# Performance work log

Hardware: AMD Instinct MI355X
Metric: run time of the kernel (lower is better)

## Reference

```python
"""Hybrid streaming-encoder trunk: DEPTH post-norm (DeepNorm) layers with parallel head groups.

Each layer: one combined input projection of the residual stream x (B, S, D) is partitioned into
  - differential-attention heads (q, k, v; NoPE; block-causal chunk mask),
  - multi-scale causal pooling channel groups (windows 2/4/8/16, mean minus token, per-group linear, per-channel scale),
  - RG-LRU channels (recurrent branch: causal depthwise conv width 4 -> RG-LRU; gate branch: GeLU),
 group outputs are concatenated and passed through one output projection; then
 x <- LayerNorm(alpha * x + mixer(x)); x <- LayerNorm(alpha * x + ffn(x)), with a dense SwiGLU on even layers
 and a top-2-of-8 expert SwiGLU on odd layers.
Input x: (BATCH, SEQ, D_MODEL) float32. Output: (BATCH, SEQ, D_MODEL).
"""
import math
import jax, jax.numpy as jnp
from jax import lax

D_MODEL = 1024
BATCH = 8
SEQ = 2048
DEPTH = 4

CHUNK = 64
Q_BLOCK = 128

ATTN_HEADS = 4
ATTN_WIDTH = D_MODEL // 2
ATTN_HEAD_DIM = ATTN_WIDTH // (2 * ATTN_HEADS)

POOL_WINDOWS = (2, 4, 8, 16)
POOL_GROUPS = len(POOL_WINDOWS)
POOL_WIDTH = D_MODEL // 4
POOL_GROUP_DIM = POOL_WIDTH // POOL_GROUPS

LRU_WIDTH = D_MODEL // 4
LRU_BLOCKS = 4
LRU_BLOCK_DIM = LRU_WIDTH // LRU_BLOCKS
LRU_C = 8.0
CONV_WIDTH = 4

MIX_WIDTH = ATTN_WIDTH + POOL_WIDTH + LRU_WIDTH
IN_WIDTH = 3 * ATTN_WIDTH + POOL_WIDTH + 2 * LRU_WIDTH
IN_SPLITS = (ATTN_WIDTH, 2 * ATTN_WIDTH, 3 * ATTN_WIDTH,
             3 * ATTN_WIDTH + POOL_WIDTH, 3 * ATTN_WIDTH + POOL_WIDTH + LRU_WIDTH)

D_FF = ((8 * D_MODEL // 3 + 127) // 128) * 128
N_EXPERTS = 8
TOP_K = 2
MOE_BLOCK = 256

LN_EPS = 1e-5
HEAD_NORM_EPS = 1e-5


def _layer_norm(x, g, b):
    xf = x.astype(jnp.float32)
    mu = jnp.mean(xf, axis=-1, keepdims=True)
    var = jnp.mean(jnp.square(xf - mu), axis=-1, keepdims=True)
    return ((xf - mu) * lax.rsqrt(var + LN_EPS) * g + b).astype(x.dtype)


def _diff_attention(q, k, v, lam, subln_g, lambda_init):
    B, S = q.shape[0], q.shape[1]
    scale = ATTN_HEAD_DIM ** -0.5
    outs = []
    for blk in range(S // Q_BLOCK):
        q0 = blk * Q_BLOCK
        k_end = q0 + Q_BLOCK
        qb = q[:, q0:k_end]
        kb = k[:, :k_end]
        vb = v[:, :k_end]
        s = jnp.einsum('bqhmd,bkhmd->bhmqk', qb, kb).astype(jnp.float32) * scale
        q_chunk = (q0 + jnp.arange(Q_BLOCK)) // CHUNK
        k_chunk = jnp.arange(k_end) // CHUNK
        mask = k_chunk[None, :] <= q_chunk[:, None]
        s = jnp.where(mask, s, -jnp.inf)
        p = jax.nn.softmax(s, axis=-1)
        p_diff = p[:, :, 0] - lam * p[:, :, 1]
        outs.append(jnp.einsum('bhqk,bkhe->bqhe', p_diff.astype(v.dtype), vb))
    o = jnp.concatenate(outs, axis=1).astype(jnp.float32)
    o = o * lax.rsqrt(jnp.mean(jnp.square(o), axis=-1, keepdims=True) + HEAD_NORM_EPS)
    o = o * subln_g * (1.0 - lambda_init)
    return o.reshape(B, S, ATTN_WIDTH).astype(v.dtype)


def _pool_mixer(u, pool_w, pool_scale):
    B, S, _ = u.shape
    ug = u.reshape(B, S, POOL_GROUPS, POOL_GROUP_DIM)
    c = jnp.cumsum(ug.astype(jnp.float32), axis=1)
    c = jnp.pad(c, ((0, 0), (1, 0), (0, 0), (0, 0)))
    t = jnp.arange(S)
    win = jnp.array(POOL_WINDOWS, dtype=jnp.int32)
    lo = jnp.maximum(t[:, None] + 1 - win[None, :], 0)
    grp = jnp.arange(POOL_GROUPS)
    window_sum = c[:, 1:] - c[:, lo, grp]
    count = (t[:, None] + 1 - lo).astype(jnp.float32)
    pooled = window_sum / count[None, :, :, None] - ug.astype(jnp.float32)
    y = jnp.einsum('bsgc,gcd->bsgd', pooled.astype(u.dtype), pool_w)
    return y.reshape(B, S, POOL_WIDTH) * pool_scale


def _linear_combine(left, right):
    a_l, b_l = left
    a_r, b_r = right
    return a_l * a_r, a_r * b_l + b_r


def _rglru_mixer(xr, xg, conv_w, conv_b, w_a, b_a, w_i, b_i, lam):
    B, S, W = xr.shape
    xp = jnp.pad(xr, ((0, 0), (CONV_WIDTH - 1, 0), (0, 0)))
    xc = conv_b + xp[:, 0:S] * conv_w[0]
    for j in range(1, CONV_WIDTH):
        xc = xc + xp[:, j:j + S] * conv_w[j]
    xb = xc.reshape(B, S, LRU_BLOCKS, LRU_BLOCK_DIM)
    r = jax.nn.sigmoid((jnp.einsum('bshc,hcd->bshd', xb, w_a).reshape(B, S, W) + b_a).astype(jnp.float32))
    i = jax.nn.sigmoid((jnp.einsum('bshc,hcd->bshd', xb, w_i).reshape(B, S, W) + b_i).astype(jnp.float32))
    log_a = -LRU_C * r * jax.nn.softplus(-lam.astype(jnp.float32))
    a = jnp.exp(log_a)
    bterm = jnp.sqrt(-jnp.expm1(2.0 * log_a)) * (i * xc.astype(jnp.float32))
    _, h = lax.associative_scan(_linear_combine, (a, bterm), axis=1)
    return h.astype(xr.dtype) * jax.nn.gelu(xg)


def _swiglu(x, w_gate, w_up, w_down):
    return (jax.nn.silu(x @ w_gate) * (x @ w_up)) @ w_down


def _moe_swiglu(x, w_router, w_gate, w_up, w_down):
    B, S, D = x.shape
    xt = x.reshape(-1, D)
    T = xt.shape[0]
    P = T * TOP_K
    logits = (xt @ w_router).astype(jnp.float32)
    top_logit, top_e = lax.top_k(logits, TOP_K)
    gate = jax.nn.softmax(top_logit, axis=-1)
    flat_e = top_e.reshape(-1)
    order = jnp.argsort(flat_e)
    e_sorted = flat_e[order]
    tok = order // TOP_K
    sizes = jnp.bincount(flat_e, length=N_EXPERTS)
    padded = (sizes + MOE_BLOCK - 1) // MOE_BLOCK * MOE_BLOCK
    start = jnp.cumsum(sizes) - sizes
    pstart = jnp.cumsum(padded) - padded
    dest = pstart[e_sorted] + jnp.arange(P) - start[e_sorted]
    n_blocks = -(-P // MOE_BLOCK) + N_EXPERTS
    rows = jnp.zeros((n_blocks * MOE_BLOCK, D), x.dtype).at[dest].set(xt[tok])
    block_start = jnp.arange(n_blocks) * MOE_BLOCK
    block_e = jnp.minimum(jnp.sum(jnp.cumsum(padded)[None, :] <= block_start[:, None], axis=1), N_EXPERTS - 1)

    def expert_block(args):
        xb, e = args
        return _swiglu(xb, w_gate[e], w_up[e], w_down[e])

    ys = lax.map(expert_block, (rows.reshape(n_blocks, MOE_BLOCK, D), block_e)).reshape(-1, D)
    contrib = ys[dest] * gate.reshape(-1)[order][:, None].astype(x.dtype)
    return jnp.zeros_like(xt).at[tok].add(contrib).reshape(B, S, D)


def setup_inputs(seed: int = 0) -> dict:
    key = jax.random.key(seed)
    ks = iter(jax.random.split(key, 32))
    n_dense = (DEPTH + 1) // 2
    n_moe = DEPTH // 2
    beta = (8.0 * DEPTH) ** -0.25
    f32 = jnp.float32

    def nrm(shape, fan_in, scale=1.0):
        return jax.random.normal(next(ks), shape, f32) * (scale * fan_in ** -0.5)

    def noise(shape, s):
        return jax.random.normal(next(ks), shape, f32) * s

    x = jax.random.normal(next(ks), (BATCH, SEQ, D_MODEL), f32)
    col_scale = jnp.concatenate([
        jnp.ones((2 * ATTN_WIDTH,), f32),
        jnp.full((ATTN_WIDTH + POOL_WIDTH + LRU_WIDTH,), beta, f32),
        jnp.ones((LRU_WIDTH,), f32)])
    w_in = nrm((DEPTH, D_MODEL, IN_WIDTH), D_MODEL) * col_scale
    w_out = nrm((DEPTH, MIX_WIDTH, D_MODEL), MIX_WIDTH, beta)
    attn_lambda = noise((DEPTH, 4, ATTN_HEAD_DIM), 0.1)
    attn_subln_g = 1.0 + noise((DEPTH, 2 * ATTN_HEAD_DIM), 0.02)
    pool_w = nrm((DEPTH, POOL_GROUPS, POOL_GROUP_DIM, POOL_GROUP_DIM), POOL_GROUP_DIM)
    pool_scale = 1.0 + noise((DEPTH, POOL_WIDTH), 0.02)
    conv_w = nrm((DEPTH, CONV_WIDTH, LRU_WIDTH), CONV_WIDTH)
    conv_b = noise((DEPTH, LRU_WIDTH), 0.02)
    lru_wa = nrm((DEPTH, LRU_BLOCKS, LRU_BLOCK_DIM, LRU_BLOCK_DIM), LRU_BLOCK_DIM)
    lru_ba = noise((DEPTH, LRU_WIDTH), 0.02)
    lru_wi = nrm((DEPTH, LRU_BLOCKS, LRU_BLOCK_DIM, LRU_BLOCK_DIM), LRU_BLOCK_DIM)
    lru_bi = noise((DEPTH, LRU_WIDTH), 0.02)
    a_c = jax.random.uniform(next(ks), (DEPTH, LRU_WIDTH), f32, 0.9, 0.999)
    a0 = a_c ** (1.0 / LRU_C)
    lru_lambda = jnp.log(a0) - jnp.log1p(-a0)
    ln1_g = 1.0 + noise((DEPTH, D_MODEL), 0.02)
    ln1_b = noise((DEPTH, D_MODEL), 0.02)
    ln2_g = 1.0 + noise((DEPTH, D_MODEL), 0.02)
    ln2_b = noise((DEPTH, D_MODEL), 0.02)
    ffn_w_gate = nrm((n_dense, D_MODEL, D_FF), D_MODEL, beta)
    ffn_w_up = nrm((n_dense, D_MODEL, D_FF), D_MODEL, beta)
    ffn_w_down = nrm((n_dense, D_FF, D_MODEL), D_FF, beta)
    router_w = nrm((n_moe, D_MODEL, N_EXPERTS), D_MODEL)
    moe_w_gate = nrm((n_moe, N_EXPERTS, D_MODEL, D_FF), D_MODEL, beta)
    moe_w_up = nrm((n_moe, N_EXPERTS, D_MODEL, D_FF), D_MODEL, beta)
    moe_w_down = nrm((n_moe, N_EXPERTS, D_FF, D_MODEL), D_FF, beta)
    return {'x': x, 'w_in': w_in, 'w_out': w_out, 'attn_lambda': attn_lambda,
            'attn_subln_g': attn_subln_g, 'pool_w': pool_w, 'pool_scale': pool_scale,
            'conv_w': conv_w, 'conv_b': conv_b, 'lru_wa': lru_wa, 'lru_ba': lru_ba,
            'lru_wi': lru_wi, 'lru_bi': lru_bi, 'lru_lambda': lru_lambda,
            'ln1_g': ln1_g, 'ln1_b': ln1_b, 'ln2_g': ln2_g, 'ln2_b': ln2_b,
            'ffn_w_gate': ffn_w_gate, 'ffn_w_up': ffn_w_up, 'ffn_w_down': ffn_w_down,
            'router_w': router_w, 'moe_w_gate': moe_w_gate, 'moe_w_up': moe_w_up,
            'moe_w_down': moe_w_down}


def reference(x, w_in, w_out, attn_lambda, attn_subln_g, pool_w, pool_scale,
              conv_w, conv_b, lru_wa, lru_ba, lru_wi, lru_bi, lru_lambda,
              ln1_g, ln1_b, ln2_g, ln2_b, ffn_w_gate, ffn_w_up, ffn_w_down,
              router_w, moe_w_gate, moe_w_up, moe_w_down):
    alpha = (2.0 * DEPTH) ** 0.25
    B, S, _ = x.shape
    for l in range(DEPTH):
        h = x @ w_in[l]
        q, k, v, u, xr, xg = jnp.split(h, IN_SPLITS, axis=-1)
        q = q.reshape(B, S, ATTN_HEADS, 2, ATTN_HEAD_DIM)
        k = k.reshape(B, S, ATTN_HEADS, 2, ATTN_HEAD_DIM)
        v = v.reshape(B, S, ATTN_HEADS, 2 * ATTN_HEAD_DIM)
        lambda_init = 0.8 - 0.6 * math.exp(-0.3 * l)
        lv = attn_lambda[l].astype(jnp.float32)
        lam = jnp.exp(jnp.sum(lv[0] * lv[1])) - jnp.exp(jnp.sum(lv[2] * lv[3])) + lambda_init
        y_attn = _diff_attention(q, k, v, lam, attn_subln_g[l], lambda_init)
        y_pool = _pool_mixer(u, pool_w[l], pool_scale[l])
        y_lru = _rglru_mixer(xr, xg, conv_w[l], conv_b[l], lru_wa[l], lru_ba[l],
                             lru_wi[l], lru_bi[l], lru_lambda[l])
        mix = jnp.concatenate([y_attn, y_pool, y_lru], axis=-1) @ w_out[l]
        x = _layer_norm(alpha * x + mix, ln1_g[l], ln1_b[l])
        if l % 2 == 0:
            f = _swiglu(x, ffn_w_gate[l // 2], ffn_w_up[l // 2], ffn_w_down[l // 2])
        else:
            f = _moe_swiglu(x, router_w[l // 2], moe_w_gate[l // 2], moe_w_up[l // 2], moe_w_down[l // 2])
        x = _layer_norm(alpha * x + f, ln2_g[l], ln2_b[l])
    return x
```

## Files before the change

kernel.hip:

```cpp
#include <hip/hip_runtime.h>
#include <hip/hip_cooperative_groups.h>
#include <cstdio>
#include <cstdint>
#include <cmath>
namespace cg = cooperative_groups;
namespace pg8 {
#define PG8_LAS __attribute__((address_space(3)))
typedef unsigned short bf16_t;
typedef short bf16x8 __attribute__((ext_vector_type(8)));
typedef float f32x4 __attribute__((ext_vector_type(4)));
typedef unsigned u32x4 __attribute__((ext_vector_type(4)));
constexpr int BM = 256, BK = 64, HALF = 128, HTB = HALF * BK * 2  , STAGE_BYTES = 8 * HTB, NXCD = 8, WGM = 8;

__host__ __device__ __forceinline__ int lds_byte(int r, int c) { const int st = (r >> 4) * 2 + (c >> 5), rr = r & 15, cc = c & 31, ob = rr * 64 + cc * 2; return st * 1024 + (ob ^ (((ob >> 9) & 1) << 5)); }
__host__ __device__ __forceinline__ void stage_rc(int b, int& R, int& C) { const int st = b / 1024, sb = b % 1024, swz = sb ^ (((sb >> 9) & 1) << 5); R = (st >> 1) * 16 + swz / 64; C = (st & 1) * 32 + (swz % 64) / 2; }
__host__ __device__ __forceinline__ int perm32(int rho) { const int n = rho >> 4, i = rho & 15; return 8 * (i >> 2) + 4 * n + (i & 3); }

struct Unit { int pm, pn, kz; };
struct Gemm { const bf16_t* A; const bf16_t* Bt; int M, N, K, ld; };

struct StaticOrder {
    int nM, nN, nwg, G, c;
    __host__ __device__ void init(int M, int N, int G_, int c_) { nM = M / BM; nN = N / BM; nwg = nM * nN; G = G_; c = c_; }
    __host__ __device__ bool next(int i, Unit& u) const {
// ... 133 lines not shown
__device__ __forceinline__ float silu_f(float x) { return x * __builtin_amdgcn_rcpf(1.0f + __expf(-x)); }
struct EpiStore {
    static constexpr bool PERM = true, AFTER_DRAIN = false;
    bf16_t* O; int ldc; int ntn;
    __device__ __forceinline__ void operator()(const f32x4 (&acc)[2][2][4][2], const Unit& u, int wr, int wc, int fr, int fq) const {
        const int row0 = u.pm * BM + wr * 64 + fr; const int col0 = (u.pn % ntn) * BM + wc * 32 + 8 * fq;
#pragma unroll
        for (int ai = 0; ai < 2; ++ai)
#pragma unroll
            for (int m = 0; m < 4; ++m) { bf16_t* rowp = O + (size_t)(row0 + ai * HALF + m * 16) * ldc + col0;
#pragma unroll
                for (int bj = 0; bj < 2; ++bj) { const f32x4 v0 = acc[ai][bj][m][0], v1 = acc[ai][bj][m][1];
                    u32x4 w; w.x = cvt_pk_bf16(v0[0], v0[1]); w.y = cvt_pk_bf16(v0[2], v0[3]); w.z = cvt_pk_bf16(v1[0], v1[1]); w.w = cvt_pk_bf16(v1[2], v1[3]);
                    *(u32x4*)(rowp + bj * HALF) = w; } }
    }
};
struct EpiSwiglu {
    static constexpr bool PERM = true, AFTER_DRAIN = false;
    bf16_t* O; int ldc; int ntn;
    __device__ __forceinline__ void operator()(const f32x4 (&acc)[2][2][4][2], const Unit& u, int wr, int wc, int fr, int fq) const {
        const int row0 = u.pm * BM + wr * 64 + fr; const int col0 = (u.pn % ntn) * HALF + wc * 32 + 8 * fq;
#pragma unroll
        for (int ai = 0; ai < 2; ++ai)
#pragma unroll
            for (int m = 0; m < 4; ++m) { bf16_t* rowp = O + (size_t)(row0 + ai * HALF + m * 16) * ldc + col0;
                const f32x4 g0 = acc[ai][0][m][0], g1 = acc[ai][0][m][1], u0 = acc[ai][1][m][0], u1 = acc[ai][1][m][1];
                u32x4 w;
                w.x = cvt_pk_bf16(silu_f(g0[0]) * u0[0], silu_f(g0[1]) * u0[1]); w.y = cvt_pk_bf16(silu_f(g0[2]) * u0[2], silu_f(g0[3]) * u0[3]);
                w.z = cvt_pk_bf16(silu_f(g1[0]) * u1[0], silu_f(g1[1]) * u1[1]); w.w = cvt_pk_bf16(silu_f(g1[2]) * u1[2], silu_f(g1[3]) * u1[3]);
                *(u32x4*)rowp = w; asm volatile("" ::: "memory"); }
    }
};
struct MoeOrder {
    StaticOrder so; int nN; int pe0, pe1, pe2, pe3, pe4, pe5, pe6, pe7;
    __device__ __forceinline__ bool next(int i, Unit& u) const {
        Unit t; if (!so.next(i, t)) return false;
        const int pm = t.pm;
        int e = (pe0 <= pm) + (pe1 <= pm) + (pe2 <= pm) + (pe3 <= pm) + (pe4 <= pm) + (pe5 <= pm) + (pe6 <= pm) + (pe7 <= pm);
        e = e > 7 ? 7 : e;
        u.pm = pm; u.pn = e * nN + t.pn; u.kz = 0; return true;
    }
    __device__ __forceinline__ void a_ready(const Unit&) const {}
    __device__ __forceinline__ void done(const Unit&) const {}
};
struct TailOrder {
    int nunits, ns, kslice, G, c, pm0, nNt, pn0, nNe; int pe0, pe1, pe2, pe3, pe4, pe5, pe6, pe7;
    __device__ __forceinline__ bool next(int i, Unit& u) const {
        const long L = (long)i * G + c; if (L >= (long)nunits * ns) return false;
        const int unit = (int)(L / ns), sl = (int)(L - (long)unit * ns);
        const int pm = pm0 + unit / nNt, pl = unit % nNt;
        int e = 0;
        if (nNe > 0) { e = (pe0 <= pm) + (pe1 <= pm) + (pe2 <= pm) + (pe3 <= pm) + (pe4 <= pm) + (pe5 <= pm) + (pe6 <= pm) + (pe7 <= pm); e = e > 7 ? 7 : e; }
        u.pm = pm; u.pn = pn0 + e * nNe + pl; u.kz = sl * kslice; return true;
    }
    __device__ __forceinline__ void a_ready(const Unit&) const {}
    __device__ __forceinline__ void done(const Unit&) const {}
};
struct EpiSlab {
    static constexpr bool PERM = false, AFTER_DRAIN = false;
    float* slab; size_t slab_stride; int ldc, pm0, pn0, ntn, kslice;
    __device__ __forceinline__ void operator()(const f32x4 (&acc)[2][2][4][2], const Unit& u, int wr, int wc, int fr, int fq) const {
        float* out = slab + (size_t)(u.kz / kslice) * slab_stride;
        const int row0 = (u.pm - pm0) * BM + wr * 64 + fr; const int col0 = ((u.pn - pn0) % ntn) * BM + wc * 32 + 4 * fq;
#pragma unroll
        for (int ai = 0; ai < 2; ++ai)
#pragma unroll
            for (int m = 0; m < 4; ++m) { const size_t off = (size_t)(row0 + ai * HALF + m * 16) * ldc + col0;
#pragma unroll
                for (int bj = 0; bj < 2; ++bj)
#pragma unroll
                    for (int n = 0; n < 2; ++n) *(f32x4*)(out + off + bj * HALF + n * 16) = acc[ai][bj][m][n]; }
    }
};
}

constexpr int NB = 8, SEQ = 2048, DM = 1024, TT = NB * SEQ, INW = 2304, FF = 2816, NEXP = 8, DEPTH = 4;
constexpr int MOE_MAXBLK = (2 * TT) / 256 + NEXP;
constexpr float LN_EPS = 1e-5f;
constexpr int NWAVES = 8, NTHR = 512;
constexpr size_t MiB = 1u << 20;
constexpr size_t WS_CTL = 0, CTL_BYTES = 256 * 1024;
constexpr size_t WS_AGG = 512 * 1024;
constexpr size_t WS_WIN = 1 * MiB;
constexpr size_t WS_TOK = 5 * MiB + 512 * 1024;
constexpr size_t WS_WOUT = 6 * MiB;
constexpr size_t WS_WGU = 8 * MiB;
constexpr size_t WS_WD = 96 * MiB;
constexpr size_t WS_X = 140 * MiB;
constexpr size_t WS_XB = 204 * MiB;
constexpr size_t WS_H = 236 * MiB;
constexpr size_t WS_MIX = 308 * MiB;
constexpr size_t WS_HID = 340 * MiB;
constexpr size_t WS_ROWS = 527 * MiB;
constexpr size_t WS_SLAB = 595 * MiB;
constexpr size_t WS_END = 683 * MiB;
constexpr int CW_CNT = 0;
constexpr int CW_FLAG = 1024;
constexpr int CW_BAR = 4096;

constexpr int LDS_BYTES = 147456;
// ... 66 lines not shown
    const float* fd = moe ? p.in[I_MD] + (size_t)(l >> 1) * NEXP * esz : p.in[I_FD] + (size_t)(l >> 1) * esz;
    for (int it = gw; it < nitems; it += NGW) {
        int r = it;
        if (r < I_IN) { transpose_item(win, DM, INW, WIN, 0, scr, r, F.lane); continue; } r -= I_IN;
        if (r < I_OUT) { const int kb = r / 32; if (kb < 8 || kb >= 12) transpose_item(wout, DM, DM, WOUT, 0, scr, r, F.lane); continue; } r -= I_OUT;
        const int e = r / I_E; r -= e * I_E;
        if (r < I_G) { transpose_item(fg + e * esz, DM, FF, WGU + (size_t)e * 2 * esz, 1, scr, r, F.lane); continue; } r -= I_G;
        if (r < I_G) { transpose_item(fu + e * esz, DM, FF, WGU + (size_t)e * 2 * esz, 2, scr, r, F.lane); continue; } r -= I_G;
        transpose_item(fd + e * esz, FF, DM, WD + (size_t)e * esz, 0, scr, r, F.lane);
    }
    {
        const float* pw = p.in[I_POOLW] + (size_t)l * 4 * 64 * 64; const float* ps = p.in[I_POOLS] + (size_t)l * 256;
        for (int idx = F.vcu * NTHR + F.tid; idx < 256 * 1024; idx += F.G * NTHR) {
            const int n = idx & 1023, kc = idx >> 10, g = kc >> 6;
            const float* pr = pw + (size_t)kc * 64; const float* sc = ps + g * 64; const float* wo = wout + (size_t)(512 + g * 64) * DM + n;
            float a = 0.f;
#pragma unroll 8
            for (int d = 0; d < 64; ++d) a += pr[d] * sc[d] * wo[(size_t)d * DM];
            WOUT[(size_t)n * DM + 512 + kc] = (bf16)(pk2(a, 0.f) & 0xffffu);
        }
    }
    if (l == 0) {
        const float* x = p.in[I_X]; bf16* XB = (bf16*)(ws + WS_XB);
        for (int m = gw; m < TT; m += NGW) {
            const f32x4* xr = (const f32x4*)(x + (size_t)m * DM) + F.lane; v2u* o = (v2u*)(XB + (size_t)m * DM) + F.lane;
#pragma unroll
            for (int j = 0; j < 4; ++j) { const f32x4 v = xr[64 * j]; v2u w; w.x = pk2(v.x, v.y); w.y = pk2(v.z, v.w); o[64 * j] = w; }
        }
    }
}

template <bool COMB, bool ROUTER>
__device__ __forceinline__ void ln_phase(const Frame& F0, const float* src, float* dst, bf16* XB, const float* gam, const float* bet, float alpha,
                                         const bf16* Y, int* tok, const float* wr, unsigned* cnt, int* blkbase) {
    const Frame F = refresh(F0);
    const int gw = F.vcu * NWAVES + F.wave, NGW = F.G * NWAVES;
    f32x4 gv[4], bv[4];
#pragma unroll
    for (int j = 0; j < 4; ++j) { gv[j] = *((const f32x4*)gam + F.lane + 64 * j); bv[j] = *((const f32x4*)bet + F.lane + 64 * j); }
    f32x4 rw[4][4][2];
    LAS unsigned* lcnt = (LAS unsigned*)(F.lds + MISC_OFF + 256);
    if (ROUTER) {
        if (F.tid < 8) lcnt[F.tid] = 0u;
        __syncthreads();
#pragma unroll
        for (int j = 0; j < 4; ++j)
#pragma unroll
            for (int i = 0; i < 4; ++i) { const int col = 4 * F.lane + 256 * j + i; rw[j][i][0] = *(const f32x4*)(wr + (size_t)col * 8); rw[j][i][1] = *(const f32x4*)(wr + (size_t)col * 8 + 4); }
    }
    for (int row = gw; row < TT; row += NGW) {
        f32x4 v[4];
#pragma unroll
        for (int j = 0; j < 4; ++j) v[j] = *((const f32x4*)(src + (size_t)row * DM) + F.lane + 64 * j);
        if (COMB) {
            const int d0 = tok[row * 8 + 6], d1 = tok[row * 8 + 7]; const float g0 = __int_as_float(tok[row * 8 + 4]), g1 = __int_as_float(tok[row * 8 + 5]);
#pragma unroll
            for (int j = 0; j < 4; ++j) {
                const v2u a = *((const v2u*)(Y + (size_t)d0 * DM) + F.lane + 64 * j), b = *((const v2u*)(Y + (size_t)d1 * DM) + F.lane + 64 * j);
                v[j].x = alpha * v[j].x + g0 * bflo(a.x) + g1 * bflo(b.x); v[j].y = alpha * v[j].y + g0 * bfhi(a.x) + g1 * bfhi(b.x);
                v[j].z = alpha * v[j].z + g0 * bflo(a.y) + g1 * bflo(b.y); v[j].w = alpha * v[j].w + g0 * bfhi(a.y) + g1 * bfhi(b.y);
            }
        }
        float s = 0.f;
#pragma unroll
        for (int j = 0; j < 4; ++j) s += (v[j].x + v[j].y) + (v[j].z + v[j].w);
        const float mean = wave_sum(s, F.lane) * (1.f / DM); float s2 = 0.f;
#pragma unroll
        for (int j = 0; j < 4; ++j) { v[j] = v[j] - mean; s2 += (v[j].x * v[j].x + v[j].y * v[j].y) + (v[j].z * v[j].z + v[j].w * v[j].w); }
        const float rstd = 1.f / sqrtf(wave_sum(s2, F.lane) * (1.f / DM) + LN_EPS);
#pragma unroll
        for (int j = 0; j < 4; ++j) {
            v[j] = v[j] * rstd * gv[j] + bv[j];
            *((f32x4*)(dst + (size_t)row * DM) + F.lane + 64 * j) = v[j];
            v2u w; w.x = pk2(v[j].x, v[j].y); w.y = pk2(v[j].z, v[j].w);
            *((v2u*)(XB + (size_t)row * DM) + F.lane + 64 * j) = w;
        }
        if (ROUTER) {
            float lg[8];
#pragma unroll
            for (int e = 0; e < 8; ++e) lg[e] = 0.f;
#pragma unroll
            for (int j = 0; j < 4; ++j)
#pragma unroll
                for (int i = 0; i < 4; ++i) {
                    const float xv = v[j][i];
                    const f32x4 w0 = rw[j][i][0], w1 = rw[j][i][1];
                    lg[0] += xv * w0.x; lg[1] += xv * w0.y; lg[2] += xv * w0.z; lg[3] += xv * w0.w;
                    lg[4] += xv * w1.x; lg[5] += xv * w1.y; lg[6] += xv * w1.z; lg[7] += xv * w1.w;
                }
#pragma unroll
            for (int e = 0; e < 8; ++e) lg[e] = wave_sum(lg[e], F.lane);
            int e0 = 0; float l0 = lg[0];
#pragma unroll
// ... 49 lines not shown
        for (int j = 0; j < W; ++j) { v[j] = (v4u){0u, 0u, 0u, 0u}; if (pos - j >= 0) v[j] = *(const v4u*)(up - (size_t)j * INW); }
        float s[8];
#pragma unroll
        for (int i = 0; i < 8; ++i) s[i] = 0.f;
#pragma unroll
        for (int j = 0; j < W; ++j) { s[0] += bflo(v[j].x); s[1] += bfhi(v[j].x); s[2] += bflo(v[j].y); s[3] += bfhi(v[j].y); s[4] += bflo(v[j].z); s[5] += bfhi(v[j].z); s[6] += bflo(v[j].w); s[7] += bfhi(v[j].w); }
        const int n = (pos + 1) < W ? (pos + 1) : W; const float inv = 1.f / (float)n;
        v4u o; o.x = pk2(s[0] * inv - bflo(v[0].x), s[1] * inv - bfhi(v[0].x)); o.y = pk2(s[2] * inv - bflo(v[0].y), s[3] * inv - bfhi(v[0].y));
        o.z = pk2(s[4] * inv - bflo(v[0].z), s[5] * inv - bfhi(v[0].z)); o.w = pk2(s[6] * inv - bflo(v[0].w), s[7] * inv - bfhi(v[0].w));
        *(v4u*)(MIX + (size_t)t * DM + 512 + ch) = o;
    }
}
__device__ __forceinline__ void pool_phase(const Frame& F0, const bf16* H, bf16* MIX) {
    const Frame F = refresh(F0);
    pool_group<0>(F, H, MIX); pool_group<1>(F, H, MIX); pool_group<2>(F, H, MIX); pool_group<3>(F, H, MIX);
}

__device__ __forceinline__ float sigmoid_f(float x) { return 1.f / (1.f + __expf(-x)); }
__device__ __forceinline__ float gelu_tanh(float x) { const float u = 0.7978845608028654f * (x + 0.044715f * x * x * x); const float t = 1.f - 2.f / (__expf(2.f * u) + 1.f); return 0.5f * x * (1.f + t); }
__device__ __forceinline__ void lru_phase(const Frame& F0, const Params& p, int l, const bf16* H, bf16* MIX, const float* XGS) {
    const Frame F = refresh(F0);
    constexpr int XCS = 68;
    LAS float* XC = (LAS float*)F.lds;
    LAS float* PB = (LAS float*)(F.lds + 69632);
    LAS float* AW = (LAS float*)(F.lds + 135168);
    LAS float* HW = (LAS float*)(F.lds + 135168 + 2048);
    LAS float* CIN = (LAS float*)(F.lds + 135168 + 4096);
    unsigned* flags = (unsigned*)(p.ws + WS_CTL) + CW_FLAG; float* agg = (float*)(p.ws + WS_AGG);
    const float* convw = p.in[I_CONVW] + (size_t)l * 4 * 256; const float* convb = p.in[I_CONVB] + (size_t)l * 256;
    for (int unit = F.vcu; unit < 256; unit += F.G) {
        const int seg = unit >> 5, bc = unit & 31, b = bc >> 2, cb = bc & 3;
        const size_t row0 = (size_t)b * SEQ + seg * 256;
        const int d = F.lane, chd = cb * 64 + d;
        __syncthreads();
        {
            const int c8 = F.tid & 7, ch = cb * 64 + c8 * 8;
            float cw[4][8], cbv[8];
#pragma unroll
            for (int i = 0; i < 8; ++i) { cbv[i] = convb[ch + i];
#pragma unroll
                for (int j = 0; j < 4; ++j) cw[j][i] = convw[j * 256 + ch + i]; }
#pragma unroll
            for (int it = 0; it < 4; ++it) {
                const int t = (F.tid >> 3) + 64 * it; const int pos = seg * 256 + t;
                float a[8];
#pragma unroll
                for (int i = 0; i < 8; ++i) a[i] = cbv[i];
#pragma unroll
                for (int j = 0; j < 4; ++j) {
                    if (pos - 3 + j >= 0) {
                        const v4u v = *(const v4u*)(H + (row0 + t - 3 + j) * INW + 1792 + ch);
                        a[0] += bflo(v.x) * cw[j][0]; a[1] += bfhi(v.x) * cw[j][1]; a[2] += bflo(v.y) * cw[j][2]; a[3] += bfhi(v.y) * cw[j][3];
                        a[4] += bflo(v.z) * cw[j][4]; a[5] += bfhi(v.z) * cw[j][5]; a[6] += bflo(v.w) * cw[j][6]; a[7] += bfhi(v.w) * cw[j][7];
                    }
                }
                LAS f32x4* o = (LAS f32x4*)(XC + t * XCS + c8 * 8);
                o[0] = (f32x4){a[0], a[1], a[2], a[3]}; o[1] = (f32x4){a[4], a[5], a[6], a[7]};
            }
        }
        __syncthreads();
        {
            const int col = F.lane & 31, hi = F.lane >> 5;
            const float* wa = p.in[I_WA] + (size_t)(l * 4 + cb) * 4096; const float* wi = p.in[I_WI] + (size_t)(l * 4 + cb) * 4096;
            bf16x8 fa[4], wfa[4][2], wfi[4][2];
#pragma unroll
            for (int ks = 0; ks < 4; ++ks)
// ... 49 lines not shown
        __syncthreads();
        float Apre = 1.f, Hpre = 0.f, Ablk = 1.f, Hblk = 0.f;
#pragma unroll
        for (int v = 0; v < 8; ++v) { const float a = AW[v * 64 + d], hh = HW[v * 64 + d];
            if (v < F.wave) { Hpre = a * Hpre + hh; Apre = a * Apre; }
            Hblk = a * Hblk + hh; Ablk = a * Ablk; }
        if (F.wave == 0) {
            if (seg < 7) {
                __hip_atomic_store(agg + (size_t)unit * 128 + d, Ablk, RLX_AGENT); __hip_atomic_store(agg + (size_t)unit * 128 + 64 + d, Hblk, RLX_AGENT);
                asm volatile("s_waitcnt vmcnt(0)" ::: "memory");
                if (F.lane == 0) __hip_atomic_store(flags + unit, (unsigned)(l + 1), __ATOMIC_RELEASE, __HIP_MEMORY_SCOPE_AGENT);
            }
            if (seg > 0) {
                unsigned spins = 0;
                for (;;) {
                    const unsigned f = (F.lane < seg) ? __hip_atomic_load(flags + F.lane * 32 + bc, RLX_AGENT) : (unsigned)(l + 1);
                    if (__all(f >= (unsigned)(l + 1))) break;
                    __builtin_amdgcn_s_sleep(2); if (++spins > (1u << 22)) break;
                }
                __builtin_amdgcn_fence(__ATOMIC_ACQUIRE, "agent");
            }
            float pa[7], ph[7];
#pragma unroll
            for (int s = 0; s < 7; ++s) { pa[s] = 1.f; ph[s] = 0.f;
                if (s < seg) { pa[s] = __hip_atomic_load(agg + (size_t)(s * 32 + bc) * 128 + d, RLX_AGENT); ph[s] = __hip_atomic_load(agg + (size_t)(s * 32 + bc) * 128 + 64 + d, RLX_AGENT); } }
            float cin = 0.f;
#pragma unroll
            for (int s = 0; s < 7; ++s) cin = pa[s] * cin + ph[s];
            CIN[d] = cin;
        }
        __syncthreads();
        {
            const float cw = Apre * CIN[d] + Hpre;
            const float* xs0 = XGS + (row0 + F.wave * 32) * 256 + chd;
#pragma unroll 1
            for (int c = 0; c < 4; ++c) {
                float xg[8];
#pragma unroll
                for (int k = 0; k < 8; ++k) { const float* xs = xs0 + (c * 8 + k) * 256;
                    xg[k] = (xs[0] + xs[(size_t)TT * 256]) + (xs[(size_t)2 * TT * 256] + xs[(size_t)3 * TT * 256]); }
#pragma unroll
                for (int k = 0; k < 8; ++k) {
                    const int t = F.wave * 32 + c * 8 + k;
                    const float hf = XC[t * XCS + d] + PB[t * 64 + d] * cw;
                    MIX[(row0 + t) * DM + 768 + chd] = (bf16)(pk2(hf * gelu_tanh(xg[k]), 0.f) & 0xffffu);
                }
            }
        }
    }
    __syncthreads();
}

constexpr int AK_STRIDE = 272, AV_STRIDE = 320, AK_BYTES = 64 * AK_STRIDE, AV_BYTES = 64 * AV_STRIDE, AOB_OFF = 40960;
constexpr float ATT_C = 0.125f * 1.4426950408889634f;
__device__ __forceinline__ s16x4 vtr(const LAS unsigned char* p) { typedef short v4i16_t __attribute__((ext_vector_type(4)));
    return __builtin_bit_cast(s16x4, __builtin_amdgcn_ds_read_tr16_b64_v4i16((LAS v4i16_t*)p)); }
__device__ __forceinline__ void attn_block(const Frame& F, const bf16* H, bf16* MIX, int b, int h, int qb, float lam, float omli, const float* subg) {
    const int tid = F.tid, lane = F.lane, wid = F.wave, m = wid >> 2, rg = wid & 3, ql = lane & 31, hi = lane >> 5;
    const int q0 = qb * 128; const size_t rowb = (size_t)b * SEQ;
    bf16x8 qr[4];
    { const bf16* qp = H + (rowb + q0 + 32 * rg + ql) * INW + h * 128 + m * 64 + 8 * hi;
#pragma unroll
      for (int d0 = 0; d0 < 4; ++d0) qr[d0] = *(const bf16x8*)(qp + 16 * d0); }
    const int NT = q0 / 64 + 2, nkv = (q0 + 32 * rg) / 64 + 1;
    f32x16 o[4];
#pragma unroll
    for (int i = 0; i < 4; ++i)
#pragma unroll
        for (int r = 0; r < 16; ++r) o[i][r] = 0.f;
    float mrun = -INFINITY, lrun = 0.f;
    const int lr = tid >> 4, lc = tid & 15;
    const bf16* kg = H + (rowb + lr) * INW + 512 + h * 128 + lc * 8;
    const bf16* vg = H + (rowb + lr) * INW + 1024 + h * 128 + lc * 8;
    LAS unsigned char* kd = F.lds + lr * AK_STRIDE + lc * 16; LAS unsigned char* vd = F.lds + AK_BYTES + lr * AV_STRIDE + lc * 16;
    v4u rk0, rk1, rv0, rv1;
    rk0 = *(const v4u*)kg; rk1 = *(const v4u*)(kg + (size_t)32 * INW); rv0 = *(const v4u*)vg; rv1 = *(const v4u*)(vg + (size_t)32 * INW);
    const LAS unsigned char* kb = F.lds + ql * AK_STRIDE + (m * 64 + 8 * hi) * 2;
    const LAS unsigned char* vb = F.lds + AK_BYTES + (4 * hi + ((lane >> 2) & 3)) * AV_STRIDE + (16 * ((lane >> 4) & 1) + 4 * (lane & 3)) * 2;
    for (int t = 0; t < NT; ++t) {
// ... 175 lines not shown
#define P_ctl WS_(unsigned, WS_CTL)
namespace pg8 {
struct EpiResid {
    static constexpr bool PERM = false, AFTER_DRAIN = false;
    int first; float alpha;
    __device__ __forceinline__ void operator()(const f32x4 (&acc)[2][2][4][2], const Unit& u, int wr, int wc, int fr, int fq) const {
        const float* base = first ? kparams().in[I_X] : (const float*)WS_(float, WS_X); float* out = WS_(float, WS_X); constexpr int ldc = DM;
        const int row0 = u.pm * BM + wr * 64 + fr; const int col0 = u.pn * BM + wc * 32 + 4 * fq;
#pragma unroll
        for (int ai = 0; ai < 2; ++ai)
#pragma unroll
            for (int m = 0; m < 4; ++m) { const size_t off = (size_t)(row0 + ai * HALF + m * 16) * ldc + col0;
#pragma unroll
                for (int bj = 0; bj < 2; ++bj)
#pragma unroll
                    for (int n = 0; n < 2; ++n) { const f32x4 bs = *(const f32x4*)(base + off + bj * HALF + n * 16);
                        *(f32x4*)(out + off + bj * HALF + n * 16) = bs * alpha + acc[ai][bj][m][n]; }
                asm volatile("" ::: "memory"); }
    }
};
}
__global__ void __launch_bounds__(NTHR, 2) mega_fwd(Params p_unused) {
    extern __shared__ __attribute__((aligned(16))) unsigned char lds_raw[];
    cg::grid_group grid = cg::this_grid();
    Frame F;
    F.lds = (LAS unsigned char*)lds_raw;
    F.tid = threadIdx.x; F.lane = F.tid & 63; F.wave = __builtin_amdgcn_readfirstlane(F.tid >> 6);
    F.G = gridDim.x; { const int bx = blockIdx.x; F.vcu = (F.G % 8 == 0) ? (bx % 8) * (F.G / 8) + bx / 8 : bx; }
    const float alpha = 1.6817928305074290f;
    const int bx = (int)blockIdx.x;
    if (F.tid < 64) ((LAS unsigned*)(F.lds + MISC_OFF))[F.tid] = 0u;
    __syncthreads();
    (void)xcd_barrier_post(P_ctl + CW_BAR, (volatile LAS unsigned*)(F.lds + MISC_OFF) + 32);
#define GRID_BAR() do { XcdBarrier b_; b_.bar = P_ctl + CW_BAR; b_.x = xb_xcc_id(); b_.st = (volatile LAS unsigned*)(F.lds + MISC_OFF) + 32; xcd_barrier(b_); } while (0)

#ifndef NO_PREP
    prep_layer(F, kparams(), 0);
#ifdef PROBE_PREP
    prep_layer(F, kparams(), 1); prep_layer(F, kparams(), 2); prep_layer(F, kparams(), 3); prep_layer(F, kparams(), 0);
#endif
#endif
    grid.sync();
#ifdef PROBE_SYNC
    for (int i = 0; i < 32; ++i) GRID_BAR();
#endif
#pragma unroll 1
    for (int l = 0; l < DEPTH; ++l) {
        const bool moe = (l & 1);
        { pg8::Gemm g{P_XB, P_WIN, TT, 2048, DM, DM}; pg8::StaticOrder S; S.init(TT, 2048, fresh_s(F.G), fresh_s(bx));
          pg8::EpiStore E{P_H, INW, INW / 256};
          pg8::gemm_phase<pg8::EpiStore, pg8::StaticOrder, true, true>(F.lds, g, S, E);
        }
        { pg8::Gemm g{P_XB, P_WIN, TT, 256, 256, DM}; pg8::TailOrder S{TT / 256, 4, 256, fresh_s(F.G), fresh_s(bx), 0, 1, 8, 0, 0, 0, 0, 0, 0, 0, 0, 0};
          pg8::EpiSlab E{P_SLAB, (size_t)TT * 256, 256, 0, 8, 1, 256};
          pg8::gemm_phase<pg8::EpiSlab, pg8::TailOrder, true, true>(F.lds, g, S, E);
        }
        GRID_BAR();
#ifndef NO_LRU
        lru_phase(F, kparams(), l, P_H, P_MIX, P_SLAB);
#ifdef PROBE_LRU
        lru_phase(F, kparams(), l, P_H, P_MIX, P_SLAB); pool_phase(F, P_H, P_MIX);
#endif
#endif
#ifndef NO_POOL
        pool_phase(F, P_H, P_MIX);
#endif
#ifndef NO_ATTN
        attn_phase(F, kparams(), l, P_H, P_MIX);
#ifdef PROBE_ATTN
        attn_phase(F, kparams(), l, P_H, P_MIX);
#endif
#endif
        GRID_BAR();
        { pg8::Gemm g{P_MIX, P_WOUT, TT, DM, DM, DM}; pg8::StaticOrder S; S.init(TT, DM, fresh_s(F.G), fresh_s(bx));
          pg8::EpiResid E{l == 0 ? 1 : 0, alpha};
#ifndef NO_G2
          pg8::gemm_phase<pg8::EpiResid, pg8::StaticOrder, false, true>(F.lds, g, S, E);
#endif
        }
        GRID_BAR();
        unsigned* cnt = P_ctl + CW_CNT + 64 * (l >> 1);
#ifndef NO_LN
        if (moe) ln_phase<false, true>(F, P_X, P_X, P_XB, kparams().in[I_LN1G] + l * DM, kparams().in[I_LN1B] + l * DM, alpha, nullptr, P_tok, kparams().in[I_ROUT] + (size_t)(l >> 1) * DM * 8, cnt, P_blkbase);
        else ln_phase<false, false>(F, P_X, P_X, P_XB, kparams().in[I_LN1G] + l * DM, kparams().in[I_LN1B] + l * DM, alpha, nullptr, nullptr, nullptr, nullptr, nullptr);
#endif
#ifdef PROBE_LN
        ln_phase<false, false>(F, P_X, (float*)P_HID, (bf16*)((unsigned char*)P_HID + 64 * MiB), kparams().in[I_LN1G] + l * DM, kparams().in[I_LN1B] + l * DM, alpha, nullptr, nullptr, nullptr, nullptr, nullptr);
        ln_phase<false, false>(F, P_X, (float*)P_HID, (bf16*)((unsigned char*)P_HID + 64 * MiB), kparams().in[I_LN1G] + l * DM, kparams().in[I_LN1B] + l * DM, alpha, nullptr, nullptr, nullptr, nullptr, nullptr);
#endif
        GRID_BAR();
        float* dst = (l == DEPTH - 1) ? kparams().out : P_X;
        if (!moe) {
            { pg8::Gemm g{P_XB, P_WGU, TT, 2 * FF, DM, DM}; pg8::StaticOrder S; S.init(TT, 2 * FF, fresh_s(F.G), fresh_s(bx));
              pg8::EpiSwiglu E{P_HID, FF, 2 * FF / 256};
#ifndef NO_G3
              pg8::gemm_phase<pg8::EpiSwiglu, pg8::StaticOrder, true, true>(F.lds, g, S, E);
#endif
#ifdef PROBE_G3
              pg8::gemm_phase<pg8::EpiSwiglu, pg8::StaticOrder, true, true>(F.lds, g, S, E);
#endif
        }
            GRID_BAR();
            { pg8::Gemm g{P_HID, P_WD, TT, DM, FF, FF}; pg8::StaticOrder S; S.init(TT, DM, fresh_s(F.G), fresh_s(bx));
              pg8::EpiResid E{0, alpha};
#ifndef NO_G4
              pg8::gemm_phase<pg8::EpiResid, pg8::StaticOrder, false, true>(F.lds, g, S, E);
#endif
        }
            GRID_BAR();
#ifndef NO_LN
            ln_phase<false, false>(F, P_X, dst, P_XB, kparams().in[I_LN2G] + l * DM, kparams().in[I_LN2B] + l * DM, alpha, nullptr, nullptr, nullptr, nullptr, nullptr);
#endif
        } else {
            moe_layout(F, cnt);
#ifndef NO_GATHER
            moe_gather(F, P_XB, P_ROWS, P_tok, P_blkbase);
#endif
            volatile LAS int* M = (volatile LAS int*)(F.lds + MISC_OFF);
            const int pe0 = M[8], pe1 = M[9], pe2 = M[10], pe3 = M[11], pe4 = M[12], pe5 = M[13], pe6 = M[14], pe7 = M[15];
            GRID_BAR();
            { pg8::Gemm g{P_ROWS, P_WGU, MOE_MAXBLK * 256, 2 * FF, DM, DM}; pg8::MoeOrder S; S.so.init(pe7 * 256, 2 * FF, fresh_s(F.G), fresh_s(bx)); S.nN = 2 * FF / 256; S.pe0 = pe0; S.pe1 = pe1; S.pe2 = pe2; S.pe3 = pe3; S.pe4 = pe4; S.pe5 = pe5; S.pe6 = pe6; S.pe7 = pe7;
              pg8::EpiSwiglu E{P_HID, FF, 2 * FF / 256};
#ifndef NO_G5
              pg8::gemm_phase<pg8::EpiSwiglu, pg8::MoeOrder, true, true>(F.lds, g, S, E);
#endif
#ifdef PROBE_MOE
              pg8::gemm_phase<pg8::EpiSwiglu, pg8::MoeOrder, true, true>(F.lds, g, S, E);
#endif
        }
            GRID_BAR();
            { pg8::Gemm g{P_HID, P_WD, MOE_MAXBLK * 256, DM, FF, FF}; pg8::MoeOrder S; S.so.init(pe7 * 256, DM, fresh_s(F.G), fresh_s(bx)); S.nN = DM / 256; S.pe0 = pe0; S.pe1 = pe1; S.pe2 = pe2; S.pe3 = pe3; S.pe4 = pe4; S.pe5 = pe5; S.pe6 = pe6; S.pe7 = pe7;
              pg8::EpiStore E{P_Y, DM, DM / 256};
#ifndef NO_G6
              pg8::gemm_phase<pg8::EpiStore, pg8::MoeOrder, true, true>(F.lds, g, S, E);
#endif
#ifdef PROBE_MOE
              pg8::gemm_phase<pg8::EpiStore, pg8::MoeOrder, true, true>(F.lds, g, S, E);
#endif
        }
            GRID_BAR();
#ifndef NO_LN
            ln_phase<true, false>(F, P_X, dst, P_XB, kparams().in[I_LN2G] + l * DM, kparams().in[I_LN2B] + l * DM, alpha, P_Y, P_tok, nullptr, nullptr, nullptr);
#endif
        }
#ifndef NO_PREP
        if (l + 1 < DEPTH) { prep_layer(F, kparams(), l + 1); GRID_BAR(); }
#endif
    }
}

extern "C" void kernel_launch(void* const* d_in, const int* in_sizes, int n_in, void* d_out, int out_size, void* d_ws, size_t ws_size, hipStream_t stream) {
    static int grid = 0;
    if (grid == 0) {
        if (n_in != 25 || ws_size < WS_END) { fprintf(stderr, "kernel_launch: unexpected n_in %d / ws %zu\n", n_in, ws_size); grid = -1; return; }
        int dev = 0, cus = 0, per_cu = 0;
        hipGetDevice(&dev); hipDeviceGetAttribute(&cus, hipDeviceAttributeMultiprocessorCount, dev);
        hipFuncSetAttribute((const void*)mega_fwd, hipFuncAttributeMaxDynamicSharedMemorySize, LDS_BYTES);
        hipOccupancyMaxActiveBlocksPerMultiprocessor(&per_cu, (const void*)mega_fwd, NTHR, LDS_BYTES);
        if (per_cu < 1) { fprintf(stderr, "kernel_launch: occupancy query says %d blocks per CU\n", per_cu); per_cu = 1; }
        grid = cus * 1;
        (void)hipGetLastError();
    }
    if (grid < 0) return;
    hipMemsetAsync((char*)d_ws + WS_CTL, 0, CTL_BYTES, stream);
    Params p{};
    for (int i = 0; i < 25; ++i) p.in[i] = (const float*)d_in[i];
    p.out = (float*)d_out; p.ws = (unsigned char*)d_ws; p.pad0 = 0; p.pad1 = 0;
    void* args[] = {&p};
    hipError_t e = hipLaunchCooperativeKernel((const void*)mega_fwd, dim3(grid), dim3(NTHR), args, LDS_BYTES, stream);
    if (e != hipSuccess) fprintf(stderr, "cooperative launch failed: %s (grid %d)\n", hipGetErrorString(e), grid);
}
```

Before: 3.747 ms.

## Split-K the MoE down-projection tail and drop the in-projection tail GEMM

The in-projection GEMM now covers the full 2304-wide output, so the separate split-K tail pass that wrote the LRU gate channels into a slab is gone. The LRU phase reads those gate values straight from H into registers. The MoE down-projection now runs normally only for the first 128 row blocks; any blocks past that go through an 11-way split-K pass into fp32 slabs, which the combine LayerNorm sums up. This is meant to balance load across CUs when the expert block count exceeds the grid. Other changes: expert offsets are read from LDS through a pointer, the tail-order and epilogue parameters become template constants, and two residual GEMMs flip a template flag. The split-K path adds extra slab traffic and a summation loop in the LayerNorm.

```diff
diff --git a/kernel.hip b/kernel.hip
--- a/kernel.hip
+++ b/kernel.hip
@@ -189,40 +189,47 @@
     }
 };
 struct MoeOrder {
-    StaticOrder so; int nN; int pe0, pe1, pe2, pe3, pe4, pe5, pe6, pe7;
+    StaticOrder so; int nN; const volatile PG8_LAS int* pend;
     __device__ __forceinline__ bool next(int i, Unit& u) const {
         Unit t; if (!so.next(i, t)) return false;
         const int pm = t.pm;
-        int e = (pe0 <= pm) + (pe1 <= pm) + (pe2 <= pm) + (pe3 <= pm) + (pe4 <= pm) + (pe5 <= pm) + (pe6 <= pm) + (pe7 <= pm);
+        int e = 0;
+#pragma unroll
+        for (int j = 0; j < 8; ++j) e += (pend[j] <= pm);
         e = e > 7 ? 7 : e;
         u.pm = pm; u.pn = e * nN + t.pn; u.kz = 0; return true;
     }
     __device__ __forceinline__ void a_ready(const Unit&) const {}
     __device__ __forceinline__ void done(const Unit&) const {}
 };
+template <int NS, int KSLICE, int PM0, int NNT, int PN0, int NNE>
 struct TailOrder {
-    int nunits, ns, kslice, G, c, pm0, nNt, pn0, nNe; int pe0, pe1, pe2, pe3, pe4, pe5, pe6, pe7;
+    int nunits, G, c; const volatile PG8_LAS int* pend;
     __device__ __forceinline__ bool next(int i, Unit& u) const {
-        const long L = (long)i * G + c; if (L >= (long)nunits * ns) return false;
-        const int unit = (int)(L / ns), sl = (int)(L - (long)unit * ns);
-        const int pm = pm0 + unit / nNt, pl = unit % nNt;
+        const int L = i * G + c; if (L >= nunits * NS) return false;
+        const int unit = L / NS, sl = L - unit * NS;
+        const int pm = PM0 + unit / NNT, pl = unit % NNT;
         int e = 0;
-        if (nNe > 0) { e = (pe0 <= pm) + (pe1 <= pm) + (pe2 <= pm) + (pe3 <= pm) + (pe4 <= pm) + (pe5 <= pm) + (pe6 <= pm) + (pe7 <= pm); e = e > 7 ? 7 : e; }
-        u.pm = pm; u.pn = pn0 + e * nNe + pl; u.kz = sl * kslice; return true;
+        if (NNE > 0) {
+#pragma unroll
+            for (int j = 0; j < 8; ++j) e += (pend[j] <= pm);
+            e = e > 7 ? 7 : e; }
+        u.pm = pm; u.pn = PN0 + e * NNE + pl; u.kz = sl * KSLICE; return true;
     }
     __device__ __forceinline__ void a_ready(const Unit&) const {}
     __device__ __forceinline__ void done(const Unit&) const {}
 };
+template <int LDC, int PM0, int PN0, int NTN, int KSLICE>
 struct EpiSlab {
     static constexpr bool PERM = false, AFTER_DRAIN = false;
-    float* slab; size_t slab_stride; int ldc, pm0, pn0, ntn, kslice;
+    float* slab; size_t slab_stride;
     __device__ __forceinline__ void operator()(const f32x4 (&acc)[2][2][4][2], const Unit& u, int wr, int wc, int fr, int fq) const {
-        float* out = slab + (size_t)(u.kz / kslice) * slab_stride;
-        const int row0 = (u.pm - pm0) * BM + wr * 64 + fr; const int col0 = ((u.pn - pn0) % ntn) * BM + wc * 32 + 4 * fq;
+        float* out = slab + (size_t)(u.kz / KSLICE) * slab_stride;
+        const int row0 = (u.pm - PM0) * BM + wr * 64 + fr; const int col0 = ((u.pn - PN0) % NTN) * BM + wc * 32 + 4 * fq;
 #pragma unroll
         for (int ai = 0; ai < 2; ++ai)
 #pragma unroll
-            for (int m = 0; m < 4; ++m) { const size_t off = (size_t)(row0 + ai * HALF + m * 16) * ldc + col0;
+            for (int m = 0; m < 4; ++m) { const size_t off = (size_t)(row0 + ai * HALF + m * 16) * LDC + col0;
 #pragma unroll
                 for (int bj = 0; bj < 2; ++bj)
 #pragma unroll
@@ -355,7 +362,7 @@
 
 template <bool COMB, bool ROUTER>
 __device__ __forceinline__ void ln_phase(const Frame& F0, const float* src, float* dst, bf16* XB, const float* gam, const float* bet, float alpha,
-                                         const bf16* Y, int* tok, const float* wr, unsigned* cnt, int* blkbase) {
+                                         const bf16* Y, int* tok, const float* wr, unsigned* cnt, int* blkbase, const float* slab) {
     const Frame F = refresh(F0);
     const int gw = F.vcu * NWAVES + F.wave, NGW = F.G * NWAVES;
     f32x4 gv[4], bv[4];
@@ -378,10 +385,23 @@
         if (COMB) {
             const int d0 = tok[row * 8 + 6], d1 = tok[row * 8 + 7]; const float g0 = __int_as_float(tok[row * 8 + 4]), g1 = __int_as_float(tok[row * 8 + 5]);
 #pragma unroll
-            for (int j = 0; j < 4; ++j) {
-                const v2u a = *((const v2u*)(Y + (size_t)d0 * DM) + F.lane + 64 * j), b = *((const v2u*)(Y + (size_t)d1 * DM) + F.lane + 64 * j);
-                v[j].x = alpha * v[j].x + g0 * bflo(a.x) + g1 * bflo(b.x); v[j].y = alpha * v[j].y + g0 * bfhi(a.x) + g1 * bfhi(b.x);
-                v[j].z = alpha * v[j].z + g0 * bflo(a.y) + g1 * bflo(b.y); v[j].w = alpha * v[j].w + g0 * bfhi(a.y) + g1 * bfhi(b.y);
+            for (int k = 0; k < 2; ++k) {
+                const int dd = k ? d1 : d0; const float gg = k ? g1 : g0;
+                if (dd < 128 * 256) {
+#pragma unroll
+                    for (int j = 0; j < 4; ++j) { const v2u a = *((const v2u*)(Y + (size_t)dd * DM) + F.lane + 64 * j);
+                        if (k == 0) v[j] = v[j] * alpha;
+                        v[j].x += gg * bflo(a.x); v[j].y += gg * bfhi(a.x); v[j].z += gg * bflo(a.y); v[j].w += gg * bfhi(a.y); }
+                } else {
+                    f32x4 t[4];
+#pragma unroll
+                    for (int j = 0; j < 4; ++j) t[j] = (f32x4){0.f, 0.f, 0.f, 0.f};
+                    for (int sl = 0; sl < 11; ++sl) {
+#pragma unroll
+                        for (int j = 0; j < 4; ++j) t[j] += *((const f32x4*)(slab + (size_t)sl * 2048 * DM + (size_t)(dd - 128 * 256) * DM) + F.lane + 64 * j); }
+#pragma unroll
+                    for (int j = 0; j < 4; ++j) { if (k == 0) v[j] = v[j] * alpha; v[j] += t[j] * gg; }
+                }
             }
         }
         float s = 0.f;
@@ -497,6 +517,9 @@
         const int seg = unit >> 5, bc = unit & 31, b = bc >> 2, cb = bc & 3;
         const size_t row0 = (size_t)b * SEQ + seg * 256;
         const int d = F.lane, chd = cb * 64 + d;
+        unsigned short xgv[32];
+#pragma unroll
+        for (int tt = 0; tt < 32; ++tt) xgv[tt] = H[(row0 + F.wave * 32 + tt) * INW + 2048 + chd];
         __syncthreads();
         {
             const int c8 = F.tid & 7, ch = cb * 64 + c8 * 8;
@@ -612,19 +635,12 @@
         __syncthreads();
         {
             const float cw = Apre * CIN[d] + Hpre;
-            const float* xs0 = XGS + (row0 + F.wave * 32) * 256 + chd;
-#pragma unroll 1
-            for (int c = 0; c < 4; ++c) {
-                float xg[8];
-#pragma unroll
-                for (int k = 0; k < 8; ++k) { const float* xs = xs0 + (c * 8 + k) * 256;
-                    xg[k] = (xs[0] + xs[(size_t)TT * 256]) + (xs[(size_t)2 * TT * 256] + xs[(size_t)3 * TT * 256]); }
-#pragma unroll
-                for (int k = 0; k < 8; ++k) {
-                    const int t = F.wave * 32 + c * 8 + k;
-                    const float hf = XC[t * XCS + d] + PB[t * 64 + d] * cw;
-                    MIX[(row0 + t) * DM + 768 + chd] = (bf16)(pk2(hf * gelu_tanh(xg[k]), 0.f) & 0xffffu);
-                }
+#pragma unroll
+            for (int tt = 0; tt < 32; ++tt) {
+                const int t = F.wave * 32 + tt;
+                const float hf = XC[t * XCS + d] + PB[t * 64 + d] * cw;
+                const float xg = __uint_as_float((unsigned)xgv[tt] << 16);
+                MIX[(row0 + t) * DM + 768 + chd] = (bf16)(pk2(hf * gelu_tanh(xg), 0.f) & 0xffffu);
             }
         }
     }
@@ -866,6 +882,7 @@
     if (F.tid < 64) ((LAS unsigned*)(F.lds + MISC_OFF))[F.tid] = 0u;
     __syncthreads();
     (void)xcd_barrier_post(P_ctl + CW_BAR, (volatile LAS unsigned*)(F.lds + MISC_OFF) + 32);
+#define PEND ((const volatile LAS int*)(F.lds + MISC_OFF) + 8)
 #define GRID_BAR() do { XcdBarrier b_; b_.bar = P_ctl + CW_BAR; b_.x = xb_xcc_id(); b_.st = (volatile LAS unsigned*)(F.lds + MISC_OFF) + 32; xcd_barrier(b_); } while (0)
 
 #ifndef NO_PREP
@@ -881,19 +898,15 @@
 #pragma unroll 1
     for (int l = 0; l < DEPTH; ++l) {
         const bool moe = (l & 1);
-        { pg8::Gemm g{P_XB, P_WIN, TT, 2048, DM, DM}; pg8::StaticOrder S; S.init(TT, 2048, fresh_s(F.G), fresh_s(bx));
+        { pg8::Gemm g{P_XB, P_WIN, TT, INW, DM, DM}; pg8::StaticOrder S; S.init(TT, INW, fresh_s(F.G), fresh_s(bx));
           pg8::EpiStore E{P_H, INW, INW / 256};
           pg8::gemm_phase<pg8::EpiStore, pg8::StaticOrder, true, true>(F.lds, g, S, E);
         }
-        { pg8::Gemm g{P_XB, P_WIN, TT, 256, 256, DM}; pg8::TailOrder S{TT / 256, 4, 256, fresh_s(F.G), fresh_s(bx), 0, 1, 8, 0, 0, 0, 0, 0, 0, 0, 0, 0};
-          pg8::EpiSlab E{P_SLAB, (size_t)TT * 256, 256, 0, 8, 1, 256};
-          pg8::gemm_phase<pg8::EpiSlab, pg8::TailOrder, true, true>(F.lds, g, S, E);
-        }
         GRID_BAR();
 #ifndef NO_LRU
-        lru_phase(F, kparams(), l, P_H, P_MIX, P_SLAB);
+        lru_phase(F, kparams(), l, P_H, P_MIX, nullptr);
 #ifdef PROBE_LRU
-        lru_phase(F, kparams(), l, P_H, P_MIX, P_SLAB); pool_phase(F, P_H, P_MIX);
+        lru_phase(F, kparams(), l, P_H, P_MIX, nullptr); pool_phase(F, P_H, P_MIX);
 #endif
 #endif
 #ifndef NO_POOL
@@ -909,18 +922,18 @@
         { pg8::Gemm g{P_MIX, P_WOUT, TT, DM, DM, DM}; pg8::StaticOrder S; S.init(TT, DM, fresh_s(F.G), fresh_s(bx));
           pg8::EpiResid E{l == 0 ? 1 : 0, alpha};
 #ifndef NO_G2
-          pg8::gemm_phase<pg8::EpiResid, pg8::StaticOrder, false, true>(F.lds, g, S, E);
+          pg8::gemm_phase<pg8::EpiResid, pg8::StaticOrder, true, true>(F.lds, g, S, E);
 #endif
         }
         GRID_BAR();
         unsigned* cnt = P_ctl + CW_CNT + 64 * (l >> 1);
 #ifndef NO_LN
-        if (moe) ln_phase<false, true>(F, P_X, P_X, P_XB, kparams().in[I_LN1G] + l * DM, kparams().in[I_LN1B] + l * DM, alpha, nullptr, P_tok, kparams().in[I_ROUT] + (size_t)(l >> 1) * DM * 8, cnt, P_blkbase);
-        else ln_phase<false, false>(F, P_X, P_X, P_XB, kparams().in[I_LN1G] + l * DM, kparams().in[I_LN1B] + l * DM, alpha, nullptr, nullptr, nullptr, nullptr, nullptr);
+        if (moe) ln_phase<false, true>(F, P_X, P_X, P_XB, kparams().in[I_LN1G] + l * DM, kparams().in[I_LN1B] + l * DM, alpha, nullptr, P_tok, kparams().in[I_ROUT] + (size_t)(l >> 1) * DM * 8, cnt, P_blkbase, nullptr);
+        else ln_phase<false, false>(F, P_X, P_X, P_XB, kparams().in[I_LN1G] + l * DM, kparams().in[I_LN1B] + l * DM, alpha, nullptr, nullptr, nullptr, nullptr, nullptr, nullptr);
 #endif
 #ifdef PROBE_LN
-        ln_phase<false, false>(F, P_X, (float*)P_HID, (bf16*)((unsigned char*)P_HID + 64 * MiB), kparams().in[I_LN1G] + l * DM, kparams().in[I_LN1B] + l * DM, alpha, nullptr, nullptr, nullptr, nullptr, nullptr);
-        ln_phase<false, false>(F, P_X, (float*)P_HID, (bf16*)((unsigned char*)P_HID + 64 * MiB), kparams().in[I_LN1G] + l * DM, kparams().in[I_LN1B] + l * DM, alpha, nullptr, nullptr, nullptr, nullptr, nullptr);
+        ln_phase<false, false>(F, P_X, (float*)P_HID, (bf16*)((unsigned char*)P_HID + 64 * MiB), kparams().in[I_LN1G] + l * DM, kparams().in[I_LN1B] + l * DM, alpha, nullptr, nullptr, nullptr, nullptr, nullptr, nullptr);
+        ln_phase<false, false>(F, P_X, (float*)P_HID, (bf16*)((unsigned char*)P_HID + 64 * MiB), kparams().in[I_LN1G] + l * DM, kparams().in[I_LN1B] + l * DM, alpha, nullptr, nullptr, nullptr, nullptr, nullptr, nullptr);
 #endif
         GRID_BAR();
         float* dst = (l == DEPTH - 1) ? kparams().out : P_X;
@@ -938,22 +951,20 @@
             { pg8::Gemm g{P_HID, P_WD, TT, DM, FF, FF}; pg8::StaticOrder S; S.init(TT, DM, fresh_s(F.G), fresh_s(bx));
               pg8::EpiResid E{0, alpha};
 #ifndef NO_G4
-              pg8::gemm_phase<pg8::EpiResid, pg8::StaticOrder, false, true>(F.lds, g, S, E);
+              pg8::gemm_phase<pg8::EpiResid, pg8::StaticOrder, true, true>(F.lds, g, S, E);
 #endif
         }
             GRID_BAR();
 #ifndef NO_LN
-            ln_phase<false, false>(F, P_X, dst, P_XB, kparams().in[I_LN2G] + l * DM, kparams().in[I_LN2B] + l * DM, alpha, nullptr, nullptr, nullptr, nullptr, nullptr);
+            ln_phase<false, false>(F, P_X, dst, P_XB, kparams().in[I_LN2G] + l * DM, kparams().in[I_LN2B] + l * DM, alpha, nullptr, nullptr, nullptr, nullptr, nullptr, nullptr);
 #endif
         } else {
             moe_layout(F, cnt);
 #ifndef NO_GATHER
             moe_gather(F, P_XB, P_ROWS, P_tok, P_blkbase);
 #endif
-            volatile LAS int* M = (volatile LAS int*)(F.lds + MISC_OFF);
-            const int pe0 = M[8], pe1 = M[9], pe2 = M[10], pe3 = M[11], pe4 = M[12], pe5 = M[13], pe6 = M[14], pe7 = M[15];
             GRID_BAR();
-            { pg8::Gemm g{P_ROWS, P_WGU, MOE_MAXBLK * 256, 2 * FF, DM, DM}; pg8::MoeOrder S; S.so.init(pe7 * 256, 2 * FF, fresh_s(F.G), fresh_s(bx)); S.nN = 2 * FF / 256; S.pe0 = pe0; S.pe1 = pe1; S.pe2 = pe2; S.pe3 = pe3; S.pe4 = pe4; S.pe5 = pe5; S.pe6 = pe6; S.pe7 = pe7;
+            { pg8::Gemm g{P_ROWS, P_WGU, MOE_MAXBLK * 256, 2 * FF, DM, DM}; pg8::MoeOrder S; S.so.init(PEND[7] * 256, 2 * FF, fresh_s(F.G), fresh_s(bx)); S.nN = 2 * FF / 256; S.pend = PEND;
               pg8::EpiSwiglu E{P_HID, FF, 2 * FF / 256};
 #ifndef NO_G5
               pg8::gemm_phase<pg8::EpiSwiglu, pg8::MoeOrder, true, true>(F.lds, g, S, E);
@@ -963,18 +974,17 @@
 #endif
         }
             GRID_BAR();
-            { pg8::Gemm g{P_HID, P_WD, MOE_MAXBLK * 256, DM, FF, FF}; pg8::MoeOrder S; S.so.init(pe7 * 256, DM, fresh_s(F.G), fresh_s(bx)); S.nN = DM / 256; S.pe0 = pe0; S.pe1 = pe1; S.pe2 = pe2; S.pe3 = pe3; S.pe4 = pe4; S.pe5 = pe5; S.pe6 = pe6; S.pe7 = pe7;
+            { pg8::Gemm g{P_HID, P_WD, MOE_MAXBLK * 256, DM, FF, FF}; pg8::MoeOrder S; S.so.init(128 * 256, DM, fresh_s(F.G), fresh_s(bx)); S.nN = DM / 256; S.pend = PEND;
               pg8::EpiStore E{P_Y, DM, DM / 256};
-#ifndef NO_G6
               pg8::gemm_phase<pg8::EpiStore, pg8::MoeOrder, true, true>(F.lds, g, S, E);
-#endif
-#ifdef PROBE_MOE
-              pg8::gemm_phase<pg8::EpiStore, pg8::MoeOrder, true, true>(F.lds, g, S, E);
-#endif
-        }
+            }
+            { pg8::Gemm g{P_HID, P_WD, MOE_MAXBLK * 256, DM, 256, FF}; typedef pg8::TailOrder<11, 256, 128, 4, 0, 4> MoeTail; MoeTail S{(PEND[7] - 128) * 4, fresh_s(F.G), fresh_s(bx), PEND};
+              typedef pg8::EpiSlab<DM, 128, 0, 4, 256> MoeSlab; MoeSlab E{P_SLAB, (size_t)2048 * DM};
+              pg8::gemm_phase<MoeSlab, MoeTail, true, true>(F.lds, g, S, E);
+            }
             GRID_BAR();
 #ifndef NO_LN
-            ln_phase<true, false>(F, P_X, dst, P_XB, kparams().in[I_LN2G] + l * DM, kparams().in[I_LN2B] + l * DM, alpha, P_Y, P_tok, nullptr, nullptr, nullptr);
+            ln_phase<true, false>(F, P_X, dst, P_XB, kparams().in[I_LN2G] + l * DM, kparams().in[I_LN2B] + l * DM, alpha, P_Y, P_tok, nullptr, nullptr, nullptr, P_SLAB);
 #endif
         }
 #ifndef NO_PREP
```

After: 3.597 ms. 4.0% less time.
